# Optimization experiments

Measured on AMD Instinct MI355X. Metric: run time of the kernel, lower is better.

The kernel has to match this reference:

```python
"""Two-layer hybrid decoder trunk with parallel head groups (Hymba-style).

Each layer holds one mixer sub-layer:
  adaLN(c)-modulated RMSNorm -> ONE combined input projection whose columns are
  partitioned into [S5 in | S5 gate | mLSTM in | mLSTM o-gate | mLSTM gate] ->
  S5 head group (64 channel groups of 16, each driving a 64-dim complex diagonal
  state, ZOH, associative scan, GELU + half-GLU) and mLSTM head group (4 heads of
  dim 256, causal conv, headwise q/k/v, exponential input gate, sigmoid forget
  gate, chunkwise-parallel stabilised matrix memory) -> each branch multiplied
  by its SiLU gate path -> concatenation over head groups -> ONE output
  projection -> adaLN-gated residual add. A final RMSNorm closes the trunk.

Inputs:  x (BATCH, SEQ, D_MODEL) float32, c (BATCH, D_MODEL) float32, per-layer
         parameters stacked on a leading DEPTH axis.
Output:  (BATCH, SEQ, D_MODEL).
"""
import math
import jax, jax.numpy as jnp
from jax import lax

D_MODEL = 1024
BATCH = 8
SEQ = 2048
DEPTH = 2

SSM_WIDTH = D_MODEL
MLSTM_WIDTH = D_MODEL
MIX_WIDTH = SSM_WIDTH + MLSTM_WIDTH
SSM_GROUP = 16
SSM_GROUPS = SSM_WIDTH // SSM_GROUP
SSM_STATE = 64
MLSTM_HEADS = 4
MLSTM_HEAD_DIM = MLSTM_WIDTH // MLSTM_HEADS
CONV_WIDTH = 4
MLSTM_CHUNK = 64
IN_COLS = 2 * SSM_WIDTH + 3 * MLSTM_WIDTH
EPS = 1e-6


def rms_norm(x, gain):
    xf = x.astype(jnp.float32)
    y = xf * lax.rsqrt(jnp.mean(xf * xf, axis=-1, keepdims=True) + EPS)
    return y * gain.astype(jnp.float32)


def s5_branch(u, lam_re, lam_im, log_dt, b_re, b_im, c_re, c_im, d_skip, w_glu, b_glu):
    """u: (B, S, SSM_WIDTH) -> (B, S, SSM_WIDTH) float32."""
    bsz, seq, _ = u.shape
    f32 = jnp.float32
    uf = u.astype(f32).reshape(bsz, seq, SSM_GROUPS, SSM_GROUP)
    lam = lax.complex(lam_re.astype(f32), lam_im.astype(f32))
    dt = jnp.exp(log_dt.astype(f32))[:, None]
    a_bar = jnp.exp(lam * dt)
    b_cplx = lax.complex(b_re.astype(f32), b_im.astype(f32))
    b_bar = ((a_bar - 1.0) / lam)[..., None] * b_cplx
    bu = jnp.einsum('bsgc,gpc->bsgp', uf.astype(jnp.complex64), b_bar)
    a_seq = jnp.broadcast_to(a_bar, (1, seq) + a_bar.shape)

    def combine(left, right):
        a_l, b_l = left
        a_r, b_r = right
        return a_r * a_l, a_r * b_l + b_r

    _, states = lax.associative_scan(combine, (a_seq, bu), axis=1)
    c_cplx = lax.complex(c_re.astype(f32), c_im.astype(f32))
    y = jnp.real(jnp.einsum('bsgp,gcp->bsgc', states, c_cplx))
    y = y + d_skip.astype(f32).reshape(SSM_GROUPS, SSM_GROUP) * uf
    y = jax.nn.gelu(y.reshape(bsz, seq, SSM_WIDTH))
    return y * jax.nn.sigmoid(y @ w_glu.astype(f32) + b_glu.astype(f32))


def mlstm_cell(q, k, v, i_pre, log_f):
    """Chunkwise stabilised mLSTM. q,k,v: (B,H,S,Dh); i_pre, log_f: (B,H,S)."""
    bsz, nh, seq, dh = q.shape
    L = MLSTM_CHUNK
    nc = seq // L

    def to_chunks(t):
        t = t.reshape((bsz, nh, nc, L) + t.shape[3:])
        return jnp.moveaxis(t, 2, 0)

    causal = jnp.tril(jnp.ones((L, L), dtype=bool))

    def step(carry, inp):
        c_mat, n_vec, m_prev = carry
        q_, k_, v_, i_, lf = inp
        b = jnp.cumsum(lf, axis=-1)
        b_tot = b[..., -1]
        log_d = jnp.where(causal, b[..., :, None] - b[..., None, :] + i_[..., None, :], -jnp.inf)
        m_inter = b + m_prev[..., None]
        m_t = jnp.maximum(m_inter, jnp.max(log_d, axis=-1))
        w_inter = jnp.exp(m_inter - m_t)
        s = jnp.einsum('bhld,bhsd->bhls', q_, k_) * jnp.exp(log_d - m_t[..., None])
        num = (w_inter[..., None] * jnp.einsum('bhvd,bhld->bhlv', c_mat, q_)
               + jnp.einsum('bhls,bhsv->bhlv', s, v_))
        den = w_inter * jnp.einsum('bhd,bhld->bhl', n_vec, q_) + jnp.sum(s, axis=-1)
        h = num / jnp.maximum(jnp.abs(den), jnp.exp(-m_t))[..., None]
        log_w = b_tot[..., None] - b + i_
        m_next = jnp.maximum(b_tot + m_prev, jnp.max(log_w, axis=-1))
        decay = jnp.exp(b_tot + m_prev - m_next)
        w = jnp.exp(log_w - m_next[..., None])
        c_mat = decay[..., None, None] * c_mat + jnp.einsum('bhs,bhsv,bhsd->bhvd', w, v_, k_)
        n_vec = decay[..., None] * n_vec + jnp.einsum('bhs,bhsd->bhd', w, k_)
        return (c_mat, n_vec, m_next), h

    init = (jnp.zeros((bsz, nh, dh, dh), jnp.float32),
            jnp.zeros((bsz, nh, dh), jnp.float32),
            jnp.zeros((bsz, nh), jnp.float32))
    _, hs = lax.scan(step, init, (to_chunks(q), to_chunks(k), to_chunks(v),
                                  to_chunks(i_pre), to_chunks(log_f)))
    return jnp.moveaxis(hs, 0, 2).reshape(bsz, nh, seq, dh)


def mlstm_branch(xm, o_pre, conv_w, conv_b, wq, wk, wv, w_gates, b_igate, b_fgate, norm_gain, skip):
    """xm, o_pre: (B, S, MLSTM_WIDTH) -> (B, S, MLSTM_WIDTH) float32."""
    bsz, seq, _ = xm.shape
    f32 = jnp.float32
    H, dh = MLSTM_HEADS, MLSTM_HEAD_DIM
    xc = lax.conv_general_dilated(
        xm, conv_w[:, None, :].astype(xm.dtype), window_strides=(1,),
        padding=[(CONV_WIDTH - 1, 0)], dimension_numbers=('NWC', 'WIO', 'NWC'),
        feature_group_count=MLSTM_WIDTH)
    xc = jax.nn.silu(xc.astype(f32) + conv_b.astype(f32))
    xmf = xm.astype(f32)
    q = jnp.einsum('bshd,hde->bshe', xc.reshape(bsz, seq, H, dh), wq.astype(f32))
    k = jnp.einsum('bshd,hde->bshe', xc.reshape(bsz, seq, H, dh), wk.astype(f32)) * (dh ** -0.5)
    v = jnp.einsum('bshd,hde->bshe', xmf.reshape(bsz, seq, H, dh), wv.astype(f32))
    qkv = jnp.concatenate([q.reshape(bsz, seq, -1), k.reshape(bsz, seq, -1),
                           v.reshape(bsz, seq, -1)], axis=-1)
    gates = qkv @ w_gates.astype(f32)
    i_pre = gates[..., :H] + b_igate.astype(f32)
    log_f = jax.nn.log_sigmoid(gates[..., H:] + b_fgate.astype(f32))
    h = mlstm_cell(q.transpose(0, 2, 1, 3), k.transpose(0, 2, 1, 3), v.transpose(0, 2, 1, 3),
                   i_pre.transpose(0, 2, 1), log_f.transpose(0, 2, 1))
    h = h.transpose(0, 2, 1, 3) * jax.nn.sigmoid(o_pre.astype(f32)).reshape(bsz, seq, H, dh)
    mu = jnp.mean(h, axis=-1, keepdims=True)
    var = jnp.mean(jnp.square(h - mu), axis=-1, keepdims=True)
    hn = ((h - mu) * lax.rsqrt(var + EPS)).reshape(bsz, seq, MLSTM_WIDTH) * norm_gain.astype(f32)
    return hn + skip.astype(f32) * xc


def hybrid_layer(x, cond, norm_gain, w_mod, b_mod, w_in,
                 ssm_lambda_re, ssm_lambda_im, ssm_log_dt, ssm_b_re, ssm_b_im, ssm_c_re, ssm_c_im,
                 ssm_d, ssm_w_glu, ssm_b_glu, ssm_out_gain,
                 m_conv_w, m_conv_b, m_wq, m_wk, m_wv, m_w_gates, m_b_igate, m_b_fgate,
                 m_norm_gain, m_skip, w_out):
    mod = jax.nn.silu(cond) @ w_mod + b_mod
    shift, scale, gate = jnp.split(mod.astype(jnp.float32), 3, axis=-1)
    h = (rms_norm(x, norm_gain) * (1.0 + scale[:, None, :]) + shift[:, None, :]).astype(x.dtype)
    proj = h @ w_in
    w = SSM_WIDTH
    ssm_in, ssm_gate, m_in, m_o, m_gate = jnp.split(
        proj, [w, 2 * w, 2 * w + MLSTM_WIDTH, 2 * w + 2 * MLSTM_WIDTH], axis=-1)
    ssm_y = s5_branch(ssm_in, ssm_lambda_re, ssm_lambda_im, ssm_log_dt, ssm_b_re, ssm_b_im,
                      ssm_c_re, ssm_c_im, ssm_d, ssm_w_glu, ssm_b_glu)
    ssm_y = rms_norm(ssm_y, ssm_out_gain) * jax.nn.silu(ssm_gate.astype(jnp.float32))
    m_y = mlstm_branch(m_in, m_o, m_conv_w, m_conv_b, m_wq, m_wk, m_wv, m_w_gates,
                       m_b_igate, m_b_fgate, m_norm_gain, m_skip)
    m_y = m_y * jax.nn.silu(m_gate.astype(jnp.float32))
    mixed = jnp.concatenate([ssm_y, m_y], axis=-1).astype(x.dtype)
    out = mixed @ w_out
    return (x.astype(jnp.float32) + gate[:, None, :] * out.astype(jnp.float32)).astype(x.dtype)


def setup_inputs(seed: int = 0) -> dict:
    key = jax.random.key(seed)
    ks = list(jax.random.split(key, 32))
    ctr = [0]

    def nk():
        ctr[0] += 1
        return ks[ctr[0] - 1]

    def nrm(shape, scale):
        return jax.random.normal(nk(), shape, jnp.float32) * scale

    L, D, W, MW = DEPTH, D_MODEL, SSM_WIDTH, MLSTM_WIDTH
    G, P, Cg = SSM_GROUPS, SSM_STATE, SSM_GROUP
    H, dh = MLSTM_HEADS, MLSTM_HEAD_DIM
    n_idx = jnp.arange(P, dtype=jnp.float32)[None, None, :]
    return {
        "x": nrm((BATCH, SEQ, D), 1.0),
        "c": nrm((BATCH, D), 1.0),
        "norm_gain": 1.0 + nrm((L, D), 0.02),
        "w_mod": nrm((L, D, 3 * D), 0.5 * D ** -0.5),
        "b_mod": nrm((L, 3 * D), 0.02),
        "w_in": nrm((L, D, IN_COLS), D ** -0.5),
        "ssm_lambda_re": -0.5 + nrm((L, G, P), 0.01),
        "ssm_lambda_im": math.pi * n_idx + nrm((L, G, P), 0.01),
        "ssm_log_dt": jax.random.uniform(nk(), (L, G), jnp.float32,
                                         minval=math.log(1e-3), maxval=math.log(1e-1)),
        "ssm_b_re": nrm((L, G, P, Cg), (2 * Cg) ** -0.5),
        "ssm_b_im": nrm((L, G, P, Cg), (2 * Cg) ** -0.5),
        "ssm_c_re": nrm((L, G, Cg, P), 0.5),
        "ssm_c_im": nrm((L, G, Cg, P), 0.5),
        "ssm_d": nrm((L, W), 1.0),
        "ssm_w_glu": nrm((L, W, W), W ** -0.5),
        "ssm_b_glu": nrm((L, W), 0.02),
        "ssm_out_gain": 1.0 + nrm((L, W), 0.02),
        "m_conv_w": nrm((L, CONV_WIDTH, MW), CONV_WIDTH ** -0.5),
        "m_conv_b": nrm((L, MW), 0.02),
        "m_wq": nrm((L, H, dh, dh), dh ** -0.5),
        "m_wk": nrm((L, H, dh, dh), dh ** -0.5),
        "m_wv": nrm((L, H, dh, dh), dh ** -0.5),
        "m_w_gates": nrm((L, 3 * MW, 2 * H), 0.1 * (3 * MW) ** -0.5),
        "m_b_igate": nrm((L, H), 0.1),
        "m_b_fgate": jnp.linspace(3.0, 6.0, H, dtype=jnp.float32)[None, :] + nrm((L, H), 0.1),
        "m_norm_gain": 1.0 + nrm((L, MW), 0.02),
        "m_skip": 1.0 + nrm((L, MW), 0.02),
        "w_out": nrm((L, MIX_WIDTH, D), MIX_WIDTH ** -0.5),
        "final_gain": 1.0 + nrm((D,), 0.02),
    }


def reference(x, c, norm_gain, w_mod, b_mod, w_in,
              ssm_lambda_re, ssm_lambda_im, ssm_log_dt, ssm_b_re, ssm_b_im, ssm_c_re, ssm_c_im,
              ssm_d, ssm_w_glu, ssm_b_glu, ssm_out_gain,
              m_conv_w, m_conv_b, m_wq, m_wk, m_wv, m_w_gates, m_b_igate, m_b_fgate,
              m_norm_gain, m_skip, w_out, final_gain):
    h = x
    for l in range(DEPTH):
        h = hybrid_layer(h, c, norm_gain[l], w_mod[l], b_mod[l], w_in[l],
                         ssm_lambda_re[l], ssm_lambda_im[l], ssm_log_dt[l], ssm_b_re[l], ssm_b_im[l],
                         ssm_c_re[l], ssm_c_im[l], ssm_d[l], ssm_w_glu[l], ssm_b_glu[l], ssm_out_gain[l],
                         m_conv_w[l], m_conv_b[l], m_wq[l], m_wk[l], m_wv[l], m_w_gates[l],
                         m_b_igate[l], m_b_fgate[l], m_norm_gain[l], m_skip[l], w_out[l])
    return rms_norm(h, final_gain).astype(x.dtype)
```

## Files before the change

kernel.hip:

```cpp
#include <hip/hip_runtime.h>
#include <cstdio>
#include <cstdint>
#include <hip/hip_cooperative_groups.h>
namespace cg = cooperative_groups;

#ifndef REPMASK
#define REPMASK 0
#endif
typedef unsigned short bf16_t;
#define DEV __device__ __forceinline__

constexpr int BATCH = 8, SEQ = 2048, DM = 1024, MTOK = BATCH * SEQ;
constexpr int NG = 64, NP = 64, GC = 16, NH = 4, DH = 256, CHUNK = 64, INC = 5120;
constexpr float EPS = 1e-6f;

DEV int opaque_tid() { int t = threadIdx.x; asm volatile("" : "+v"(t)); return t; }
#define TIDH (opaque_tid() & 255)
#define HALF (opaque_tid() >> 8)
DEV float bf2f(bf16_t v) { return __uint_as_float(((unsigned)v) << 16); }
typedef __bf16 bf16n2 __attribute__((ext_vector_type(2)));
typedef float f32n2 __attribute__((ext_vector_type(2)));
DEV bf16_t f2bf(float f) { __bf16 b = (__bf16)f; return __builtin_bit_cast(unsigned short, b); }
DEV unsigned pk2(float lo, float hi) { f32n2 v = {lo, hi}; bf16n2 b = __builtin_convertvector(v, bf16n2); return __builtin_bit_cast(unsigned, b); }
DEV float sigmoidf_(float x) { return 1.f / (1.f + __expf(-x)); }
DEV float siluf_(float x) { return x / (1.f + __expf(-x)); }
DEV float geluf_(float x) { const float t2 = 1.5957691216057308f * (x + 0.044715f * x * x * x); return x / (1.f + __expf(-t2)); }
DEV float logsigmoidf_(float x) { return fminf(x, 0.f) - log1pf(__expf(-fabsf(x))); }

DEV float wave_sum(float v) {
#pragma unroll
    for (int o = 1; o < 64; o <<= 1) v += __shfl_xor(v, o);
    return v;
}
DEV float block_sum256(float v, float* red) {
    v = wave_sum(v);
    __syncthreads();
    if ((TIDH & 63) == 0) red[TIDH >> 6] = v;
    __syncthreads();
    return red[0] + red[1] + red[2] + red[3];
}

DEV void k_mod(int vb, float* ldsf, const float* c, const float* w_mod, const float* b_mod, float* mod) {
    float (*sc)[DM] = (float (*)[DM])ldsf;
    const int l = vb / 12, n = (vb % 12) * 256 + TIDH;
    __syncthreads();
    for (int i = TIDH; i < BATCH * DM; i += 256) sc[i / DM][i % DM] = siluf_(c[i]);
    __syncthreads();
    float acc[BATCH];
#pragma unroll
// ... 532 lines not shown
            gemm_mainloop(shm, c, g.H + (long)brow * DM, g.H, 1 << 20, DM, g.Wt + (long)(4096 + bcol) * DM, DM, 16, acc);
            efr = c.fr; efq = c.fq; asm volatile("" : "+v"(efr), "+v"(efq));
#pragma unroll
            for (int m = 0; m < 8; ++m) {
                SCHED();
                const int row = brow + c.wr * 128 + m * 16 + efr;
#pragma unroll
                for (int n = 0; n < 4; ++n) {
                    const int col = bcol + c.wc * 64 + n * 16 + efq * 4;
                    const uint2 hv = *(const uint2*)(g.HC + (size_t)row * DM + col);
                    f32x4 o;
                    o[0] = bf2f(hv.x & 0xffff) * siluf_(acc[m][n][0]); o[1] = bf2f(hv.x >> 16) * siluf_(acc[m][n][1]);
                    o[2] = bf2f(hv.y & 0xffff) * siluf_(acc[m][n][2]); o[3] = bf2f(hv.y >> 16) * siluf_(acc[m][n][3]);
                    *(uint2*)(g.HC + (size_t)row * DM + col) = pack4(o);
                }
            }
        }
    }
}


namespace g8 {
constexpr int BK = 64, HALFT = 128, HTB = HALFT * BK * 2;
DEV int perm32(int rho) { const int n = rho >> 4, i = rho & 15; return 8 * (i >> 2) + 4 * n + (i & 3); }
struct Unit { const char* A; const char* B; int pm, pn, tag; };
template <class Epi, class Sched>
DEV void gemm_phase(LAS char* lds, const Sched& S, const Epi& E) {
    const int tid = opaque_tid(), wid = __builtin_amdgcn_readfirstlane(tid >> 6), lane = tid & 63, wr = wid >> 2, wc = wid & 3, fr = lane & 15, fq = lane >> 4;
    constexpr int lda = Sched::lda, ldb = Sched::ldb, nt = Sched::K / BK;
    unsigned voffA[2], voffB[2];
#pragma unroll
    for (int i = 0; i < 2; ++i) { int R, C; stage_rc(tid * 16 + i * 8192, R, C); const int Rb = (R & ~31) + perm32(R & 31);
        voffA[i] = (unsigned)(R * lda + C) * 2u; voffB[i] = (unsigned)(Rb * ldb + C) * 2u; asm volatile("" : "+v"(voffA[i]), "+v"(voffB[i])); }
    constexpr size_t kstep = (size_t)(BK * 2), hstepA = (size_t)HALFT * lda * 2, hstepB = (size_t)HALFT * ldb * 2;
    const unsigned ldsw = (unsigned)wid * 1024u;
    const int aoff = lds_byte(wr * 64 + fr, fq * 8), boff = lds_byte(wc * 32 + fr, fq * 8);
#define G8_SA(b, h) (((b) * 2 + (h)) * HTB)
#define G8_SB(b, h) ((4 + (b) * 2 + (h)) * HTB)
#define G8_STAGE(bufoff, gbase, voff) do { _Pragma("unroll") for (int _i = 0; _i < 2; ++_i) \
        __builtin_amdgcn_global_load_lds((const unsigned*)((const char*)(gbase) + (voff)[_i]), (LAS unsigned*)(lds + (bufoff) + ldsw + _i * 8192), 16, 0, 0); } while (0)
#define G8_LDA(dst, b, h) do { _Pragma("unroll") for (int m = 0; m < 4; ++m) _Pragma("unroll") for (int k = 0; k < 2; ++k) dst[m][k] = *(const LAS bf16x8*)(lds + G8_SA(b, h) + aoff + m * 2048 + k * 1024); } while (0)
#define G8_LDB(dst, b, h) do { _Pragma("unroll") for (int n = 0; n < 2; ++n) _Pragma("unroll") for (int k = 0; k < 2; ++k) dst[n][k] = *(const LAS bf16x8*)(lds + G8_SB(b, h) + boff + n * 2048 + k * 1024); } while (0)
#define G8_MMA(ai, bj, At, Bt) do { __builtin_amdgcn_s_setprio(1); _Pragma("unroll") for (int m = 0; m < 4; ++m) _Pragma("unroll") for (int n = 0; n < 2; ++n) _Pragma("unroll") for (int k = 0; k < 2; ++k) \
        acc[ai][bj][m][n] = __builtin_amdgcn_mfma_f32_16x16x32_bf16(Bt[n][k], At[m][k], acc[ai][bj][m][n], 0, 0, 0); __builtin_amdgcn_s_setprio(0); } while (0)
#define G8_WAIT_V(n) asm volatile("s_waitcnt vmcnt(" #n ")" ::: "memory")
#define G8_WAIT_L(n) asm volatile("s_waitcnt lgkmcnt(" #n ")" ::: "memory")
#define G8_BAR __builtin_amdgcn_s_barrier()
#define G8_SCHED __builtin_amdgcn_sched_barrier(0)
    Unit cur, nxt; int ui = 0;
    if (!S.next(0, cur)) return;
    f32x4 acc[2][2][4][2];
#pragma unroll
    for (int a = 0; a < 2; ++a)
#pragma unroll
        for (int b = 0; b < 2; ++b)
#pragma unroll
            for (int m = 0; m < 4; ++m)
#pragma unroll
                for (int n = 0; n < 2; ++n) acc[a][b][m][n] = (f32x4){0.f, 0.f, 0.f, 0.f};
    bf16x8 At[4][2], B0[2][2], B1[2][2];
    const char* cA = cur.A; const char* cB = cur.B;
    G8_STAGE(G8_SB(0, 0), cB, voffB); G8_STAGE(G8_SB(0, 1), cB + hstepB, voffB); G8_STAGE(G8_SA(0, 0), cA, voffA); G8_STAGE(G8_SA(0, 1), cA + hstepA, voffA);
    if (wr == 1) G8_BAR;
    G8_WAIT_V(2); G8_BAR;
    G8_STAGE(G8_SB(1, 0), cB + kstep, voffB); G8_STAGE(G8_SA(1, 0), cA + kstep, voffA); G8_STAGE(G8_SB(1, 1), cB + hstepB + kstep, voffB);
    G8_WAIT_V(6); G8_BAR;
    for (;;) {
        const bool has_next = S.next(ui + 1, nxt);
        const char* nA = has_next ? nxt.A : cA; const char* nB = has_next ? nxt.B : cB;
#pragma nounroll
        for (int t = 0; t < nt; t += 2) {
            const bool last = (t == nt - 2);
            const char* a1 = cA + (size_t)(t + 1) * kstep;
            const char* a2 = last ? nA : cA + (size_t)(t + 2) * kstep; const char* b2 = last ? nB : cB + (size_t)(t + 2) * kstep;
            const char* a3 = a2 + kstep; const char* b3 = b2 + kstep;
            G8_LDB(B0, 0, 0); G8_LDB(B1, 0, 1); G8_SCHED; G8_LDA(At, 0, 0); G8_STAGE(G8_SA(1, 1), a1 + hstepA, voffA);
            G8_WAIT_V(8); G8_WAIT_L(0); G8_BAR; G8_MMA(0, 0, At, B0); G8_MMA(0, 1, At, B1); G8_BAR; G8_SCHED;
            G8_LDA(At, 0, 1); G8_STAGE(G8_SB(0, 0), b2, voffB); G8_STAGE(G8_SB(0, 1), b2 + hstepB, voffB); G8_STAGE(G8_SA(0, 0), a2, voffA);
            G8_WAIT_V(8); G8_WAIT_L(0); G8_BAR; G8_MMA(1, 0, At, B0); G8_MMA(1, 1, At, B1); G8_BAR; G8_SCHED;
            G8_LDB(B0, 1, 0); G8_LDB(B1, 1, 1); G8_SCHED; G8_LDA(At, 1, 0); G8_STAGE(G8_SA(0, 1), a2 + hstepA, voffA);
            G8_WAIT_V(8); G8_WAIT_L(0); G8_BAR; G8_MMA(0, 0, At, B0); G8_MMA(0, 1, At, B1); G8_BAR; G8_SCHED;
            G8_LDA(At, 1, 1); G8_STAGE(G8_SB(1, 0), b3, voffB); G8_STAGE(G8_SB(1, 1), b3 + hstepB, voffB); G8_STAGE(G8_SA(1, 0), a3, voffA);
            G8_WAIT_V(8); G8_WAIT_L(0); G8_BAR; G8_MMA(1, 0, At, B0); G8_MMA(1, 1, At, B1); G8_BAR; G8_SCHED;
        }
        if (wr == 0) G8_BAR;
        E(lds, acc, cur, wr, wc, fr, fq, wid, lane);
        if (!has_next) break;
#pragma unroll
        for (int a = 0; a < 2; ++a)
#pragma unroll
            for (int b = 0; b < 2; ++b)
#pragma unroll
                for (int m = 0; m < 4; ++m)
#pragma unroll
                    for (int n = 0; n < 2; ++n) acc[a][b][m][n] = (f32x4){0.f, 0.f, 0.f, 0.f};
        cur = nxt; cA = nA; cB = nB; ++ui;
        if (wr == 1) G8_BAR;
    }
    G8_WAIT_V(0);
    G8_BAR;
#undef G8_SA
#undef G8_SB
#undef G8_STAGE
#undef G8_LDA
#undef G8_LDB
#undef G8_MMA
#undef G8_WAIT_V
#undef G8_WAIT_L
#undef G8_BAR
#undef G8_SCHED
}
DEV u32x4 pk8(const f32x4 a, const f32x4 b) { return (u32x4){pk2(a[0], a[1]), pk2(a[2], a[3]), pk2(b[0], b[1]), pk2(b[2], b[3])}; }
DEV void un8(const u32x4 v, float* f) { unpack8(make_uint4(v[0], v[1], v[2], v[3]), f); }
#define G8_ROWS_BEGIN _Pragma("unroll") for (int ai = 0; ai < 2; ++ai) _Pragma("unroll") for (int m = 0; m < 4; ++m) { const int rl = 128 * ai + 64 * wr + 16 * m + fr;
#define G8_ROWS_END }

struct SchedG1 { static constexpr int K = 1024, lda = 1024, ldb = 1024; const bf16_t* H; const bf16_t* Wt; int bid, G;
    DEV bool next(int i, Unit& u) const { const int t = bid + i * G; if (t >= 512) return false; int pm, pn; tile_map(t, 8, pm, pn);
        u.pm = pm; u.pn = pn; u.tag = 0; u.A = (const char*)(H + (size_t)pm * 256 * DM); u.B = (const char*)(Wt + (size_t)((pn < 4) ? pn * 256 : 2048 + (pn - 4) * 256) * DM); return true; } };
struct EpiG1 { bf16_t* U; bf16_t* MI;
    DEV void operator()(LAS char*, const f32x4 (&acc)[2][2][4][2], const Unit& u, int wr, int wc, int fr, int fq, int, int) const {
        bf16_t* C = (u.pn < 4) ? U : MI; const int c0 = (u.pn & 3) * 256 + 32 * wc + 8 * fq;
        G8_ROWS_BEGIN bf16_t* rp = C + (size_t)(u.pm * 256 + rl) * DM + c0;
#pragma unroll
            for (int bj = 0; bj < 2; ++bj) *(u32x4*)(rp + 128 * bj) = pk8(acc[ai][bj][m][0], acc[ai][bj][m][1]); G8_ROWS_END } };
struct SchedGlu { static constexpr int K = 1024, lda = 1024, ldb = 1024; const bf16_t* Y; const bf16_t* Wt; int bid, G;
    DEV bool next(int i, Unit& u) const { const int t = bid + i * G; if (t >= 256) return false; int pm, pn; tile_map(t, 4, pm, pn);
        u.pm = pm; u.pn = pn; u.tag = 0; u.A = (const char*)(Y + (size_t)pm * 256 * DM); u.B = (const char*)(Wt + (size_t)pn * 256 * DM); return true; } };
struct EpiGlu { const bf16_t* Y; bf16_t* Z; const float* bias; float* rowss;
    DEV void operator()(LAS char*, const f32x4 (&acc)[2][2][4][2], const Unit& u, int wr, int wc, int fr, int fq, int, int) const {
        const int c0 = u.pn * 256 + 32 * wc + 8 * fq;
        G8_ROWS_BEGIN const size_t ro = (size_t)(u.pm * 256 + rl) * DM + c0; float ss = 0.f;
#pragma unroll
            for (int bj = 0; bj < 2; ++bj) {
                float y8[8]; un8(*(const u32x4*)(Y + ro + 128 * bj), y8);
                const float4 b0 = *(const float4*)(bias + c0 + 128 * bj), b1 = *(const float4*)(bias + c0 + 128 * bj + 4);
                f32x4 o0, o1;
                o0[0] = y8[0] * sigmoidf_(acc[ai][bj][m][0][0] + b0.x); o0[1] = y8[1] * sigmoidf_(acc[ai][bj][m][0][1] + b0.y); o0[2] = y8[2] * sigmoidf_(acc[ai][bj][m][0][2] + b0.z); o0[3] = y8[3] * sigmoidf_(acc[ai][bj][m][0][3] + b0.w);
                o1[0] = y8[4] * sigmoidf_(acc[ai][bj][m][1][0] + b1.x); o1[1] = y8[5] * sigmoidf_(acc[ai][bj][m][1][1] + b1.y); o1[2] = y8[6] * sigmoidf_(acc[ai][bj][m][1][2] + b1.z); o1[3] = y8[7] * sigmoidf_(acc[ai][bj][m][1][3] + b1.w);
                const u32x4 pk = pk8(o0, o1); *(u32x4*)(Z + ro + 128 * bj) = pk;
                float r8[8]; un8(pk, r8);
#pragma unroll
                for (int e = 0; e < 8; ++e) ss += r8[e] * r8[e];
            }
            ss += __shfl_xor(ss, 16); ss += __shfl_xor(ss, 32);
            if (fq == 0) rowss[(size_t)(u.pn * 4 + wc) * MTOK + u.pm * 256 + rl] = ss; G8_ROWS_END } };
struct SchedQkv { static constexpr int K = 256, lda = 1024, ldb = 256; const bf16_t* XC; const bf16_t* MI; const bf16_t* Wt; int bid, G;
    DEV bool next(int i, Unit& u) const { const int t = bid + i * G; if (t >= 768) return false; int pm, pn; tile_map(t, 12, pm, pn);
        u.pm = pm; u.pn = pn; u.tag = 0; u.A = (const char*)(((pn >> 2) == 2 ? MI : XC) + (size_t)pm * 256 * DM + (pn & 3) * 256); u.B = (const char*)(Wt + (size_t)pn * 256 * 256); return true; } };
struct EpiQkv { bf16_t* Q; bf16_t* Kk; bf16_t* V;
    DEV void operator()(LAS char*, const f32x4 (&acc)[2][2][4][2], const Unit& u, int wr, int wc, int fr, int fq, int, int) const {
        const int which = u.pn >> 2; bf16_t* C = sel3(which, Q, Kk, V); const float sc = (which == 1) ? 0.0625f : 1.f;
        const int c0 = (u.pn & 3) * 256 + 32 * wc + 8 * fq;
        G8_ROWS_BEGIN bf16_t* rp = C + (size_t)(u.pm * 256 + rl) * DM + c0;
#pragma unroll
            for (int bj = 0; bj < 2; ++bj) *(u32x4*)(rp + 128 * bj) = pk8(acc[ai][bj][m][0] * sc, acc[ai][bj][m][1] * sc); G8_ROWS_END } };
struct SchedOut { static constexpr int K = 2048, lda = 2048, ldb = 2048; const bf16_t* MX; const bf16_t* Wt; int bid, G;
    DEV bool next(int i, Unit& u) const { const int t = bid + i * G; if (t >= 256) return false; int pm, pn; tile_map(t, 4, pm, pn);
        u.pm = pm; u.pn = pn; u.tag = 0; u.A = (const char*)(MX + (size_t)pm * 256 * 2048); u.B = (const char*)(Wt + (size_t)pn * 256 * 2048); return true; } };
template <bool FINAL>
struct EpiOutN { const float* xin; float* xout; const float* gate; const float* ngain; const float* modn; bf16_t* Hn; float* xss; unsigned* cnt; unsigned* tmo;
    DEV void operator()(LAS char* lds, f32x4 (&acc)[2][2][4][2], const Unit& u, int wr, int wc, int fr, int fq, int wid, int lane) const {
        asm volatile("" : "+v"(fr), "+v"(fq));
        LAS float* red = (LAS float*)(lds + 131072);
        LAS float* rst = (LAS float*)(lds + 131072 + 4096);
        const int c0 = u.pn * 256 + 32 * wc + 8 * fq, bidx = (u.pm * 256) / SEQ; const float* gp = gate + (size_t)bidx * 3 * DM + c0;
        G8_ROWS_BEGIN const size_t ro = (size_t)(u.pm * 256 + rl) * DM + c0; float ss = 0.f;
#pragma unroll
            for (int bj = 0; bj < 2; ++bj)
#pragma unroll
                for (int n = 0; n < 2; ++n) {
                    const float4 xi = *(const float4*)(xin + ro + 128 * bj + 4 * n), g4 = *(const float4*)(gp + 128 * bj + 4 * n);
                    f32x4 o; o[0] = xi.x + g4.x * acc[ai][bj][m][n][0]; o[1] = xi.y + g4.y * acc[ai][bj][m][n][1]; o[2] = xi.z + g4.z * acc[ai][bj][m][n][2]; o[3] = xi.w + g4.w * acc[ai][bj][m][n][3];
                    acc[ai][bj][m][n] = o; ss += (o[0] * o[0] + o[1] * o[1]) + (o[2] * o[2] + o[3] * o[3]);
                    if (!FINAL) *(float4*)(xout + ro + 128 * bj + 4 * n) = make_float4(o[0], o[1], o[2], o[3]); }
            ss += __shfl_xor(ss, 16); ss += __shfl_xor(ss, 32);
            if (fq == 0) red[wid * 128 + 64 * ai + 16 * m + fr] = ss; G8_ROWS_END
        asm volatile("s_waitcnt lgkmcnt(0)" ::: "memory"); __builtin_amdgcn_s_barrier();
        const int tid = wid * 64 + lane;
        if (tid < 256) {
// ... 11 lines not shown
        if (tid < 256) {
            const float* xp = xss + (size_t)(u.pm * 256 + tid) * 4;
            const float t_ = __hip_atomic_load(xp, __ATOMIC_RELAXED, __HIP_MEMORY_SCOPE_AGENT) + __hip_atomic_load(xp + 1, __ATOMIC_RELAXED, __HIP_MEMORY_SCOPE_AGENT)
                           + __hip_atomic_load(xp + 2, __ATOMIC_RELAXED, __HIP_MEMORY_SCOPE_AGENT) + __hip_atomic_load(xp + 3, __ATOMIC_RELAXED, __HIP_MEMORY_SCOPE_AGENT);
            rst[tid] = rsqrtf(t_ * (1.f / DM) + EPS);
        }
        asm volatile("s_waitcnt vmcnt(0) lgkmcnt(0)" ::: "memory"); __builtin_amdgcn_s_barrier();
        const float* shp = modn + (size_t)bidx * 3 * DM + c0;
        G8_ROWS_BEGIN const size_t ro = (size_t)(u.pm * 256 + rl) * DM + c0; const float rs = rst[rl];
#pragma unroll
            for (int bj = 0; bj < 2; ++bj) {
                const float4 g0 = *(const float4*)(ngain + c0 + 128 * bj), g1 = *(const float4*)(ngain + c0 + 128 * bj + 4);
                if (FINAL) {
                    *(float4*)(xout + ro + 128 * bj) = make_float4(acc[ai][bj][m][0][0] * rs * g0.x, acc[ai][bj][m][0][1] * rs * g0.y, acc[ai][bj][m][0][2] * rs * g0.z, acc[ai][bj][m][0][3] * rs * g0.w);
                    *(float4*)(xout + ro + 128 * bj + 4) = make_float4(acc[ai][bj][m][1][0] * rs * g1.x, acc[ai][bj][m][1][1] * rs * g1.y, acc[ai][bj][m][1][2] * rs * g1.z, acc[ai][bj][m][1][3] * rs * g1.w);
                } else {
                    const float4 h0 = *(const float4*)(shp + 128 * bj), h1 = *(const float4*)(shp + 128 * bj + 4), s0 = *(const float4*)(shp + DM + 128 * bj), s1 = *(const float4*)(shp + DM + 128 * bj + 4);
                    f32x4 o0, o1;
                    o0[0] = acc[ai][bj][m][0][0] * rs * g0.x * (1.f + s0.x) + h0.x; o0[1] = acc[ai][bj][m][0][1] * rs * g0.y * (1.f + s0.y) + h0.y; o0[2] = acc[ai][bj][m][0][2] * rs * g0.z * (1.f + s0.z) + h0.z; o0[3] = acc[ai][bj][m][0][3] * rs * g0.w * (1.f + s0.w) + h0.w;
                    o1[0] = acc[ai][bj][m][1][0] * rs * g1.x * (1.f + s1.x) + h1.x; o1[1] = acc[ai][bj][m][1][1] * rs * g1.y * (1.f + s1.y) + h1.y; o1[2] = acc[ai][bj][m][1][2] * rs * g1.z * (1.f + s1.z) + h1.z; o1[3] = acc[ai][bj][m][1][3] * rs * g1.w * (1.f + s1.w) + h1.w;
                    *(u32x4*)(Hn + ro + 128 * bj) = pk8(o0, o1);
                } } G8_ROWS_END
    } };
struct SchedG2s { static constexpr int K = 1024, lda = 1024, ldb = 1024; const bf16_t* H; const bf16_t* Wt; int bid;
    DEV bool next(int i, Unit& u) const { if (i >= 1) return false; int pm, pn; tile_map(bid, 4, pm, pn);
        u.pm = pm; u.pn = pn; u.tag = 0; u.A = (const char*)(H + (size_t)pm * 256 * DM); u.B = (const char*)(Wt + (size_t)(1024 + pn * 256) * DM); return true; } };
struct SchedG2m { static constexpr int K = 1024, lda = 1024, ldb = 1024; const bf16_t* H; const bf16_t* Wt; int bid;
    DEV bool next(int i, Unit& u) const { if (i >= 2) return false; int pm, pn; tile_map(bid, 4, pm, pn);
        u.pm = pm; u.pn = pn; u.tag = i + 1; u.A = (const char*)(H + (size_t)pm * 256 * DM); u.B = (const char*)(Wt + (size_t)((i == 0 ? 3072 : 4096) + pn * 256) * DM); return true; } };
struct EpiG2s { const bf16_t* Z; const float* rstd; const float* og; bf16_t* MX;
    DEV void operator()(LAS char* lds, f32x4 (&acc)[2][2][4][2], const Unit& u, int wr, int wc, int fr, int fq, int wid, int lane) const {
        asm volatile("" : "+v"(fr), "+v"(fq));
        const int c0 = u.pn * 256 + 32 * wc + 8 * fq;
        {
            G8_ROWS_BEGIN const int row = u.pm * 256 + rl; const float rs = rstd[row];
#pragma unroll
                for (int bj = 0; bj < 2; ++bj) {
                    float z8[8]; un8(*(const u32x4*)(Z + (size_t)row * DM + c0 + 128 * bj), z8);
                    const float4 g0 = *(const float4*)(og + c0 + 128 * bj), g1 = *(const float4*)(og + c0 + 128 * bj + 4);
                    f32x4 o0, o1;
                    o0[0] = z8[0] * rs * g0.x * siluf_(acc[ai][bj][m][0][0]); o0[1] = z8[1] * rs * g0.y * siluf_(acc[ai][bj][m][0][1]); o0[2] = z8[2] * rs * g0.z * siluf_(acc[ai][bj][m][0][2]); o0[3] = z8[3] * rs * g0.w * siluf_(acc[ai][bj][m][0][3]);
                    o1[0] = z8[4] * rs * g1.x * siluf_(acc[ai][bj][m][1][0]); o1[1] = z8[5] * rs * g1.y * siluf_(acc[ai][bj][m][1][1]); o1[2] = z8[6] * rs * g1.z * siluf_(acc[ai][bj][m][1][2]); o1[3] = z8[7] * rs * g1.w * siluf_(acc[ai][bj][m][1][3]);
                    *(u32x4*)(MX + (size_t)row * 2048 + c0 + 128 * bj) = pk8(o0, o1); } G8_ROWS_END
        }
    } };
struct EpiG2m { const bf16_t* HC; const bf16_t* XC; const float* ngain; const float* skip; bf16_t* MX;
    DEV void operator()(LAS char* lds, f32x4 (&acc)[2][2][4][2], const Unit& u, int wr, int wc, int fr, int fq, int wid, int lane) const {
        asm volatile("" : "+v"(fr), "+v"(fq));
        const int c0 = u.pn * 256 + 32 * wc + 8 * fq;
        if (u.tag == 1) {
// ... 275 lines not shown
                    bf16x8 bfv[3];
#pragma unroll
                    for (int vt = 0; vt < 3; ++vt) { bfv[vt][0] = wl[kk][vt][0]; bfv[vt][1] = wl[kk][vt][1]; bfv[vt][2] = wl[kk][vt][2]; bfv[vt][3] = wl[kk][vt][3];
                        bfv[vt][4] = wh[kk][vt][0]; bfv[vt][5] = wh[kk][vt][1]; bfv[vt][6] = wh[kk][vt][2]; bfv[vt][7] = wh[kk][vt][3]; }
#pragma unroll
                    for (int i = 0; i < 2; ++i) {
                        bf16x8 af; af[0] = kl[kk][i][0]; af[1] = kl[kk][i][1]; af[2] = kl[kk][i][2]; af[3] = kl[kk][i][3]; af[4] = kh[kk][i][0]; af[5] = kh[kk][i][1]; af[6] = kh[kk][i][2]; af[7] = kh[kk][i][3];
#pragma unroll
                        for (int vt = 0; vt < 3; ++vt) cacc[i][vt] = __builtin_amdgcn_mfma_f32_16x16x32_bf16(af, bfv[vt], cacc[i][vt], 0, 0, 0);
                    }
                }
            }
            __syncthreads();
            if (wid < 4 && !(SKIP & 16)) {
                const f32x4 pm4 = *(const LAS f32x4*)(tp + j * 64 + 16 * tt + 4 * fq);
                const f32x4 bc4 = *(const LAS f32x4*)(tb + j * 64 + 16 * tt + 4 * fq);
#pragma unroll
                for (int vt = 0; vt < 3; ++vt)
#pragma unroll
                    for (int r = 0; r < 4; ++r) nacc[vt][r] += part[(16 * tt + 4 * fq + r) * PRS + 16 * vt + fr];
#pragma unroll
                for (int r = 0; r < 4; ++r) {
                    const float den = __shfl(nacc[2][r], lane & 48);
                    const float inv = 1.f / fmaxf(fabsf(den), __expf(-(bc4[r] + fmaxf(m_prev, pm4[r]))));
                    LAS bf16_t* hrow = (LAS bf16_t*)(shm + HST + (16 * tt + 4 * fq + r) * 80);
                    hrow[fr] = f2bf(nacc[0][r] * inv);
                    hrow[16 + fr] = f2bf(nacc[1][r] * inv);
                }
                asm volatile("s_waitcnt lgkmcnt(0)" ::: "memory");
                {
                    const int rw = 16 * tt + (lane >> 2), pc = lane & 3;
                    const u32x4 hv = *(const LAS u32x4*)(shm + HST + rw * 80 + pc * 16);
                    *(uint4*)(hc + cb + (size_t)rw * DM + vs * 32 + pc * 8) = make_uint4(hv[0], hv[1], hv[2], hv[3]);
                }
            }
#pragma unroll
            for (int i = 0; i < 2; ++i)
#pragma unroll
                for (int vt = 0; vt < 3; ++vt) {
                    u32x2 o; o[0] = pk2(cacc[i][vt][0], cacc[i][vt][1]); o[1] = pk2(cacc[i][vt][2], cacc[i][vt][3]);
                    *(LAS u32x2*)(shm + CB + (16 * vt + fr) * RS + (16 * (2 * wid + i) + 4 * fq) * 2) = o;
                }
            m_prev = btot + mxc;
        }
    }
}

// ... 97 lines not shown
#pragma unroll
        for (int q = 0; q < NQ; ++q) kn[q] = *(const LAS bf16x8*)(kb + (wid + 8 * (Q0 + q) - 2 * sn) * 512);
        wn = *(const bf16x8*)(wsp + (size_t)sn * 64 * 8);
#pragma unroll
        for (int nt = 0; nt < 4; ++nt) sac[nt] = __builtin_amdgcn_mfma_f32_16x16x32_bf16(wcur, bu[nt], sac[nt], 0, 0, 0);
#pragma unroll
        for (int q = 0; q < NQ; ++q)
#pragma unroll
            for (int nt = 0; nt < 4; ++nt) acc[Q0 + q][nt] = __builtin_amdgcn_mfma_f32_16x16x32_bf16(kf[q], bu[nt], acc[Q0 + q][nt], 0, 0, 0);
#pragma unroll
        for (int nt = 0; nt < 4; ++nt) bu[nt] = bn[nt];
#pragma unroll
        for (int q = 0; q < NQ; ++q) kf[q] = kn[q];
        wcur = wn;
    }
}
DEV void s5_phase(LAS char* shm, const bf16_t* Uin, bf16_t* Yout, const char* tab, const float* dskip) {
    const int tid = opaque_tid(), wid = __builtin_amdgcn_readfirstlane(tid >> 6), lane = tid & 63, fr = lane & 15, fq = lane >> 4;
    constexpr int PLANE = 64 * 528, KTL = 2 * PLANE, SL = KTL + 33 * 512, HB = SL + 64 * 528, SRS = 528, HRS = 272, TSEG = HB + 64 * 272;
    const bf16_t* KT = (const bf16_t*)(tab + T_KT_OFF); const bf16_t* WS = (const bf16_t*)(tab + T_WS_OFF); const bf16_t* VV = (const bf16_t*)(tab + T_V_OFF);
    const float2* AL = (const float2*)(tab + T_AL_OFF);
    for (int item = blockIdx.x; item < BATCH * NG; item += gridDim.x) {
        const int xcd_ = item & 7, j_ = (item >> 3) & 31, g = xcd_ * 8 + (j_ & 7), b = (j_ >> 3) + 4 * (item >> 8);
        const bf16_t* Ub = Uin + (size_t)b * SEQ * DM + g * GC;
        bf16_t* Yb = Yout + (size_t)b * SEQ * DM + g * GC;
        __syncthreads();
#pragma unroll
        for (int i = 0; i < 8; ++i) {
            const int idx = tid + 512 * i, tok = idx >> 1, hf = idx & 1;
            const uint4 uv = *(const uint4*)(Ub + (size_t)tok * DM + hf * 8);
            *(LAS u32x4*)(shm + hf * PLANE + (tok >> 5) * 528 + (tok & 31) * 16) = (u32x4){uv.x, uv.y, uv.z, uv.w};
        }
        for (int idx = tid; idx < 33 * 32; idx += 512) {
            const uint4 kv = *(const uint4*)(KT + (size_t)g * KT_G + idx * 8);
            *(LAS u32x4*)(shm + KTL + idx * 16) = (u32x4){kv.x, kv.y, kv.z, kv.w};
        }
        __syncthreads();
        f32x4 acc[4][4], sac[4];
#pragma unroll
        for (int q = 0; q < 4; ++q)
#pragma unroll
            for (int nt = 0; nt < 4; ++nt) acc[q][nt] = (f32x4){0.f, 0.f, 0.f, 0.f};
#pragma unroll
        for (int nt = 0; nt < 4; ++nt) sac[nt] = (f32x4){0.f, 0.f, 0.f, 0.f};
        const bf16_t* wsp = WS + (size_t)g * WS_G + ((size_t)(wid * 16) * 64 + lane) * 8;
        const int h2 = wid >> 1;
        s5_p1_range<4>(shm, 0, h2, wid, fr, fq, wsp, acc, sac);
        s5_p1_range<3>(shm, h2 + 1, 4 + h2, wid, fr, fq, wsp, acc, sac);
        s5_p1_range<2>(shm, 5 + h2, 8 + h2, wid, fr, fq, wsp, acc, sac);
        s5_p1_range<1>(shm, 9 + h2, 12 + h2, wid, fr, fq, wsp, acc, sac);
        if (13 + h2 <= 15) {
            const LAS char* ub = shm + (fq & 1) * PLANE + fr * 528 + (fq >> 1) * 16;
            for (int sp = 13 + h2; sp <= 15; ++sp) {
// ... 43 lines not shown
            bf16x8 hb[4], vn[4];
#pragma unroll
            for (int nt = 0; nt < 4; ++nt) hb[nt] = *(const LAS bf16x8*)(shm + HB + (16 * nt + fr) * HRS + (32 * ks + 8 * fq) * 2);
#pragma unroll
            for (int q = 0; q < 4; ++q) vn[q] = (ks < 3) ? *(const bf16x8*)(vvp + ((size_t)((wid + 8 * q) * 4 + ks + 1) * 64) * 8) : va[q];
#pragma unroll
            for (int q = 0; q < 4; ++q)
#pragma unroll
                for (int nt = 0; nt < 4; ++nt) acc[q][nt] = __builtin_amdgcn_mfma_f32_16x16x32_bf16(va[q], hb[nt], acc[q][nt], 0, 0, 0);
#pragma unroll
            for (int q = 0; q < 4; ++q) va[q] = vn[q];
        }
        const float4 dsk = *(const float4*)(dskip + g * GC + 4 * fq);
#pragma unroll
        for (int q = 0; q < 4; ++q) {
            const int i = wid + 8 * q;
#pragma unroll
            for (int nt = 0; nt < 4; ++nt) {
                const int n = 16 * nt + fr;
                const u32x2 uu = *(const LAS u32x2*)(shm + (fq >> 1) * PLANE + n * 528 + i * 16 + ((4 * fq) & 7) * 2);
                f32x4 o;
                o[0] = geluf_(acc[q][nt][0] + dsk.x * bf2f((bf16_t)(uu[0] & 0xffff))); o[1] = geluf_(acc[q][nt][1] + dsk.y * bf2f((bf16_t)(uu[0] >> 16)));
                o[2] = geluf_(acc[q][nt][2] + dsk.z * bf2f((bf16_t)(uu[1] & 0xffff))); o[3] = geluf_(acc[q][nt][3] + dsk.w * bf2f((bf16_t)(uu[1] >> 16)));
                *(uint2*)(Yb + (size_t)(n * 32 + i) * DM + 4 * fq) = pack4(o);
            }
        }
    }
}


DEV void norm_rows(const float* x, const float* gain, const float* modl, bf16_t* h) {
    const int tid = opaque_tid(), lane = tid & 63, gw = blockIdx.x * 8 + (tid >> 6), NGW = gridDim.x * 8;
    for (int m = gw; m < MTOK; m += NGW) {
        const float4* xr = (const float4*)(x + (size_t)m * DM) + lane;
        float4 v[4]; float ss = 0.f;
#pragma unroll
        for (int j = 0; j < 4; ++j) { v[j] = xr[64 * j]; ss += v[j].x * v[j].x + v[j].y * v[j].y + v[j].z * v[j].z + v[j].w * v[j].w; }
        const float rstd = rsqrtf(wave_sum(ss) * (1.f / DM) + EPS);
        const float* shift = modl + (size_t)(m / SEQ) * 3 * DM; const float* scale = shift + DM;
#pragma unroll
        for (int j = 0; j < 4; ++j) {
            const int n = 4 * lane + 256 * j;
            const float4 g = *(const float4*)(gain + n), sc = *(const float4*)(scale + n), sh = *(const float4*)(shift + n);
            f32x4 o; o[0] = v[j].x * rstd * g.x * (1.f + sc.x) + sh.x; o[1] = v[j].y * rstd * g.y * (1.f + sc.y) + sh.y;
            o[2] = v[j].z * rstd * g.z * (1.f + sc.z) + sh.z; o[3] = v[j].w * rstd * g.w * (1.f + sc.w) + sh.w;
            *(uint2*)(h + (size_t)m * DM + n) = pack4(o);
        }
// ... 486 lines not shown
```

Baseline: 1.251 ms.

## Store S5 input/output in group-major layout and use fast reciprocal

The S5 input U and its GLU input Y move from token-major rows of width 1024 to a group-major layout of [64 groups][tokens][16]. The S5 scan kernel then reads and writes contiguous 32-byte rows per token rather than strided slices of a 2 KB row. The GEMM template gains per-schedule A-operand addressing so the GLU GEMM can read this layout, with its own k and half steps. Separately, sigmoid, SiLU, GELU and the mLSTM normaliser use the hardware approximate reciprocal instead of IEEE division, which costs some precision.

```diff
diff --git a/kernel.hip b/kernel.hip
--- a/kernel.hip
+++ b/kernel.hip
@@ -22,9 +22,9 @@
 typedef float f32n2 __attribute__((ext_vector_type(2)));
 DEV bf16_t f2bf(float f) { __bf16 b = (__bf16)f; return __builtin_bit_cast(unsigned short, b); }
 DEV unsigned pk2(float lo, float hi) { f32n2 v = {lo, hi}; bf16n2 b = __builtin_convertvector(v, bf16n2); return __builtin_bit_cast(unsigned, b); }
-DEV float sigmoidf_(float x) { return 1.f / (1.f + __expf(-x)); }
-DEV float siluf_(float x) { return x / (1.f + __expf(-x)); }
-DEV float geluf_(float x) { const float t2 = 1.5957691216057308f * (x + 0.044715f * x * x * x); return x / (1.f + __expf(-t2)); }
+DEV float sigmoidf_(float x) { return __builtin_amdgcn_rcpf(1.f + __expf(-x)); }
+DEV float siluf_(float x) { return x * __builtin_amdgcn_rcpf(1.f + __expf(-x)); }
+DEV float geluf_(float x) { const float t2 = 1.5957691216057308f * (x + 0.044715f * x * x * x); return x * __builtin_amdgcn_rcpf(1.f + __expf(-t2)); }
 DEV float logsigmoidf_(float x) { return fminf(x, 0.f) - log1pf(__expf(-fabsf(x))); }
 
 DEV float wave_sum(float v) {
@@ -603,6 +603,7 @@
 
 namespace g8 {
 constexpr int BK = 64, HALFT = 128, HTB = HALFT * BK * 2;
+#define G8_A_ROWMAJOR static constexpr size_t kstepA = 128, hstepA = (size_t)128 * lda * 2; static DEV unsigned aoff(int R, int C) { return (unsigned)(R * lda + C) * 2u; }
 DEV int perm32(int rho) { const int n = rho >> 4, i = rho & 15; return 8 * (i >> 2) + 4 * n + (i & 3); }
 struct Unit { const char* A; const char* B; int pm, pn, tag; };
 template <class Epi, class Sched>
@@ -612,8 +613,8 @@
     unsigned voffA[2], voffB[2];
 #pragma unroll
     for (int i = 0; i < 2; ++i) { int R, C; stage_rc(tid * 16 + i * 8192, R, C); const int Rb = (R & ~31) + perm32(R & 31);
-        voffA[i] = (unsigned)(R * lda + C) * 2u; voffB[i] = (unsigned)(Rb * ldb + C) * 2u; asm volatile("" : "+v"(voffA[i]), "+v"(voffB[i])); }
-    constexpr size_t kstep = (size_t)(BK * 2), hstepA = (size_t)HALFT * lda * 2, hstepB = (size_t)HALFT * ldb * 2;
+        voffA[i] = Sched::aoff(R, C); voffB[i] = (unsigned)(Rb * ldb + C) * 2u; asm volatile("" : "+v"(voffA[i]), "+v"(voffB[i])); }
+    constexpr size_t kstep = (size_t)(BK * 2), kstepA = Sched::kstepA, hstepA = Sched::hstepA, hstepB = (size_t)HALFT * ldb * 2;
     const unsigned ldsw = (unsigned)wid * 1024u;
     const int aoff = lds_byte(wr * 64 + fr, fq * 8), boff = lds_byte(wc * 32 + fr, fq * 8);
 #define G8_SA(b, h) (((b) * 2 + (h)) * HTB)
@@ -644,7 +645,7 @@
     G8_STAGE(G8_SB(0, 0), cB, voffB); G8_STAGE(G8_SB(0, 1), cB + hstepB, voffB); G8_STAGE(G8_SA(0, 0), cA, voffA); G8_STAGE(G8_SA(0, 1), cA + hstepA, voffA);
     if (wr == 1) G8_BAR;
     G8_WAIT_V(2); G8_BAR;
-    G8_STAGE(G8_SB(1, 0), cB + kstep, voffB); G8_STAGE(G8_SA(1, 0), cA + kstep, voffA); G8_STAGE(G8_SB(1, 1), cB + hstepB + kstep, voffB);
+    G8_STAGE(G8_SB(1, 0), cB + kstep, voffB); G8_STAGE(G8_SA(1, 0), cA + kstepA, voffA); G8_STAGE(G8_SB(1, 1), cB + hstepB + kstep, voffB);
     G8_WAIT_V(6); G8_BAR;
     for (;;) {
         const bool has_next = S.next(ui + 1, nxt);
@@ -652,9 +653,9 @@
 #pragma nounroll
         for (int t = 0; t < nt; t += 2) {
             const bool last = (t == nt - 2);
-            const char* a1 = cA + (size_t)(t + 1) * kstep;
-            const char* a2 = last ? nA : cA + (size_t)(t + 2) * kstep; const char* b2 = last ? nB : cB + (size_t)(t + 2) * kstep;
-            const char* a3 = a2 + kstep; const char* b3 = b2 + kstep;
+            const char* a1 = cA + (size_t)(t + 1) * kstepA;
+            const char* a2 = last ? nA : cA + (size_t)(t + 2) * kstepA; const char* b2 = last ? nB : cB + (size_t)(t + 2) * kstep;
+            const char* a3 = a2 + kstepA; const char* b3 = b2 + kstep;
             G8_LDB(B0, 0, 0); G8_LDB(B1, 0, 1); G8_SCHED; G8_LDA(At, 0, 0); G8_STAGE(G8_SA(1, 1), a1 + hstepA, voffA);
             G8_WAIT_V(8); G8_WAIT_L(0); G8_BAR; G8_MMA(0, 0, At, B0); G8_MMA(0, 1, At, B1); G8_BAR; G8_SCHED;
             G8_LDA(At, 0, 1); G8_STAGE(G8_SB(0, 0), b2, voffB); G8_STAGE(G8_SB(0, 1), b2 + hstepB, voffB); G8_STAGE(G8_SA(0, 0), a2, voffA);
@@ -696,25 +697,31 @@
 #define G8_ROWS_BEGIN _Pragma("unroll") for (int ai = 0; ai < 2; ++ai) _Pragma("unroll") for (int m = 0; m < 4; ++m) { const int rl = 128 * ai + 64 * wr + 16 * m + fr;
 #define G8_ROWS_END }
 
-struct SchedG1 { static constexpr int K = 1024, lda = 1024, ldb = 1024; const bf16_t* H; const bf16_t* Wt; int bid, G;
+struct SchedG1 { static constexpr int K = 1024, lda = 1024, ldb = 1024; G8_A_ROWMAJOR const bf16_t* H; const bf16_t* Wt; int bid, G;
     DEV bool next(int i, Unit& u) const { const int t = bid + i * G; if (t >= 512) return false; int pm, pn; tile_map(t, 8, pm, pn);
         u.pm = pm; u.pn = pn; u.tag = 0; u.A = (const char*)(H + (size_t)pm * 256 * DM); u.B = (const char*)(Wt + (size_t)((pn < 4) ? pn * 256 : 2048 + (pn - 4) * 256) * DM); return true; } };
 struct EpiG1 { bf16_t* U; bf16_t* MI;
     DEV void operator()(LAS char*, const f32x4 (&acc)[2][2][4][2], const Unit& u, int wr, int wc, int fr, int fq, int, int) const {
-        bf16_t* C = (u.pn < 4) ? U : MI; const int c0 = (u.pn & 3) * 256 + 32 * wc + 8 * fq;
-        G8_ROWS_BEGIN bf16_t* rp = C + (size_t)(u.pm * 256 + rl) * DM + c0;
-#pragma unroll
-            for (int bj = 0; bj < 2; ++bj) *(u32x4*)(rp + 128 * bj) = pk8(acc[ai][bj][m][0], acc[ai][bj][m][1]); G8_ROWS_END } };
-struct SchedGlu { static constexpr int K = 1024, lda = 1024, ldb = 1024; const bf16_t* Y; const bf16_t* Wt; int bid, G;
+        const int c0 = (u.pn & 3) * 256 + 32 * wc + 8 * fq;
+        if (u.pn < 4) {
+            G8_ROWS_BEGIN const int row = u.pm * 256 + rl;
+#pragma unroll
+                for (int bj = 0; bj < 2; ++bj) { const int cc = c0 + 128 * bj; *(u32x4*)(U + (size_t)(cc >> 4) * MTOK * 16 + (size_t)row * 16 + (cc & 15)) = pk8(acc[ai][bj][m][0], acc[ai][bj][m][1]); } G8_ROWS_END
+        } else {
+            G8_ROWS_BEGIN bf16_t* rp = MI + (size_t)(u.pm * 256 + rl) * DM + c0;
+#pragma unroll
+                for (int bj = 0; bj < 2; ++bj) *(u32x4*)(rp + 128 * bj) = pk8(acc[ai][bj][m][0], acc[ai][bj][m][1]); G8_ROWS_END
+        } } };
+struct SchedGlu { static constexpr int K = 1024, lda = 1024, ldb = 1024; static constexpr size_t kstepA = (size_t)4 * MTOK * 32, hstepA = (size_t)128 * 32; static DEV unsigned aoff(int R, int C) { return (unsigned)((C >> 4) * (MTOK * 32) + R * 32 + (C & 15) * 2); } const bf16_t* Y; const bf16_t* Wt; int bid, G;
     DEV bool next(int i, Unit& u) const { const int t = bid + i * G; if (t >= 256) return false; int pm, pn; tile_map(t, 4, pm, pn);
-        u.pm = pm; u.pn = pn; u.tag = 0; u.A = (const char*)(Y + (size_t)pm * 256 * DM); u.B = (const char*)(Wt + (size_t)pn * 256 * DM); return true; } };
+        u.pm = pm; u.pn = pn; u.tag = 0; u.A = (const char*)(Y + (size_t)pm * 256 * 16); u.B = (const char*)(Wt + (size_t)pn * 256 * DM); return true; } };
 struct EpiGlu { const bf16_t* Y; bf16_t* Z; const float* bias; float* rowss;
     DEV void operator()(LAS char*, const f32x4 (&acc)[2][2][4][2], const Unit& u, int wr, int wc, int fr, int fq, int, int) const {
         const int c0 = u.pn * 256 + 32 * wc + 8 * fq;
         G8_ROWS_BEGIN const size_t ro = (size_t)(u.pm * 256 + rl) * DM + c0; float ss = 0.f;
 #pragma unroll
             for (int bj = 0; bj < 2; ++bj) {
-                float y8[8]; un8(*(const u32x4*)(Y + ro + 128 * bj), y8);
+                float y8[8]; { const int cc = c0 + 128 * bj; un8(*(const u32x4*)(Y + (size_t)(cc >> 4) * MTOK * 16 + (size_t)(u.pm * 256 + rl) * 16 + (cc & 15)), y8); }
                 const float4 b0 = *(const float4*)(bias + c0 + 128 * bj), b1 = *(const float4*)(bias + c0 + 128 * bj + 4);
                 f32x4 o0, o1;
                 o0[0] = y8[0] * sigmoidf_(acc[ai][bj][m][0][0] + b0.x); o0[1] = y8[1] * sigmoidf_(acc[ai][bj][m][0][1] + b0.y); o0[2] = y8[2] * sigmoidf_(acc[ai][bj][m][0][2] + b0.z); o0[3] = y8[3] * sigmoidf_(acc[ai][bj][m][0][3] + b0.w);
@@ -726,7 +733,7 @@
             }
             ss += __shfl_xor(ss, 16); ss += __shfl_xor(ss, 32);
             if (fq == 0) rowss[(size_t)(u.pn * 4 + wc) * MTOK + u.pm * 256 + rl] = ss; G8_ROWS_END } };
-struct SchedQkv { static constexpr int K = 256, lda = 1024, ldb = 256; const bf16_t* XC; const bf16_t* MI; const bf16_t* Wt; int bid, G;
+struct SchedQkv { static constexpr int K = 256, lda = 1024, ldb = 256; G8_A_ROWMAJOR const bf16_t* XC; const bf16_t* MI; const bf16_t* Wt; int bid, G;
     DEV bool next(int i, Unit& u) const { const int t = bid + i * G; if (t >= 768) return false; int pm, pn; tile_map(t, 12, pm, pn);
         u.pm = pm; u.pn = pn; u.tag = 0; u.A = (const char*)(((pn >> 2) == 2 ? MI : XC) + (size_t)pm * 256 * DM + (pn & 3) * 256); u.B = (const char*)(Wt + (size_t)pn * 256 * 256); return true; } };
 struct EpiQkv { bf16_t* Q; bf16_t* Kk; bf16_t* V;
@@ -736,7 +743,7 @@
         G8_ROWS_BEGIN bf16_t* rp = C + (size_t)(u.pm * 256 + rl) * DM + c0;
 #pragma unroll
             for (int bj = 0; bj < 2; ++bj) *(u32x4*)(rp + 128 * bj) = pk8(acc[ai][bj][m][0] * sc, acc[ai][bj][m][1] * sc); G8_ROWS_END } };
-struct SchedOut { static constexpr int K = 2048, lda = 2048, ldb = 2048; const bf16_t* MX; const bf16_t* Wt; int bid, G;
+struct SchedOut { static constexpr int K = 2048, lda = 2048, ldb = 2048; G8_A_ROWMAJOR const bf16_t* MX; const bf16_t* Wt; int bid, G;
     DEV bool next(int i, Unit& u) const { const int t = bid + i * G; if (t >= 256) return false; int pm, pn; tile_map(t, 4, pm, pn);
         u.pm = pm; u.pn = pn; u.tag = 0; u.A = (const char*)(MX + (size_t)pm * 256 * 2048); u.B = (const char*)(Wt + (size_t)pn * 256 * 2048); return true; } };
 template <bool FINAL>
@@ -794,10 +801,10 @@
                     *(u32x4*)(Hn + ro + 128 * bj) = pk8(o0, o1);
                 } } G8_ROWS_END
     } };
-struct SchedG2s { static constexpr int K = 1024, lda = 1024, ldb = 1024; const bf16_t* H; const bf16_t* Wt; int bid;
+struct SchedG2s { static constexpr int K = 1024, lda = 1024, ldb = 1024; G8_A_ROWMAJOR const bf16_t* H; const bf16_t* Wt; int bid;
     DEV bool next(int i, Unit& u) const { if (i >= 1) return false; int pm, pn; tile_map(bid, 4, pm, pn);
         u.pm = pm; u.pn = pn; u.tag = 0; u.A = (const char*)(H + (size_t)pm * 256 * DM); u.B = (const char*)(Wt + (size_t)(1024 + pn * 256) * DM); return true; } };
-struct SchedG2m { static constexpr int K = 1024, lda = 1024, ldb = 1024; const bf16_t* H; const bf16_t* Wt; int bid;
+struct SchedG2m { static constexpr int K = 1024, lda = 1024, ldb = 1024; G8_A_ROWMAJOR const bf16_t* H; const bf16_t* Wt; int bid;
     DEV bool next(int i, Unit& u) const { if (i >= 2) return false; int pm, pn; tile_map(bid, 4, pm, pn);
         u.pm = pm; u.pn = pn; u.tag = i + 1; u.A = (const char*)(H + (size_t)pm * 256 * DM); u.B = (const char*)(Wt + (size_t)((i == 0 ? 3072 : 4096) + pn * 256) * DM); return true; } };
 struct EpiG2s { const bf16_t* Z; const float* rstd; const float* og; bf16_t* MX;
@@ -1119,7 +1126,7 @@
 #pragma unroll
                 for (int r = 0; r < 4; ++r) {
                     const float den = __shfl(nacc[2][r], lane & 48);
-                    const float inv = 1.f / fmaxf(fabsf(den), __expf(-(bc4[r] + fmaxf(m_prev, pm4[r]))));
+                    const float inv = __builtin_amdgcn_rcpf(fmaxf(fabsf(den), __expf(-(bc4[r] + fmaxf(m_prev, pm4[r])))));
                     LAS bf16_t* hrow = (LAS bf16_t*)(shm + HST + (16 * tt + 4 * fq + r) * 80);
                     hrow[fr] = f2bf(nacc[0][r] * inv);
                     hrow[16 + fr] = f2bf(nacc[1][r] * inv);
@@ -1263,13 +1270,13 @@
     const float2* AL = (const float2*)(tab + T_AL_OFF);
     for (int item = blockIdx.x; item < BATCH * NG; item += gridDim.x) {
         const int xcd_ = item & 7, j_ = (item >> 3) & 31, g = xcd_ * 8 + (j_ & 7), b = (j_ >> 3) + 4 * (item >> 8);
-        const bf16_t* Ub = Uin + (size_t)b * SEQ * DM + g * GC;
-        bf16_t* Yb = Yout + (size_t)b * SEQ * DM + g * GC;
+        const bf16_t* Ub = Uin + ((size_t)g * MTOK + (size_t)b * SEQ) * 16;
+        bf16_t* Yb = Yout + ((size_t)g * MTOK + (size_t)b * SEQ) * 16;
         __syncthreads();
 #pragma unroll
         for (int i = 0; i < 8; ++i) {
             const int idx = tid + 512 * i, tok = idx >> 1, hf = idx & 1;
-            const uint4 uv = *(const uint4*)(Ub + (size_t)tok * DM + hf * 8);
+            const uint4 uv = *(const uint4*)(Ub + (size_t)tok * 16 + hf * 8);
             *(LAS u32x4*)(shm + hf * PLANE + (tok >> 5) * 528 + (tok & 31) * 16) = (u32x4){uv.x, uv.y, uv.z, uv.w};
         }
         for (int idx = tid; idx < 33 * 32; idx += 512) {
@@ -1359,7 +1366,7 @@
                 f32x4 o;
                 o[0] = geluf_(acc[q][nt][0] + dsk.x * bf2f((bf16_t)(uu[0] & 0xffff))); o[1] = geluf_(acc[q][nt][1] + dsk.y * bf2f((bf16_t)(uu[0] >> 16)));
                 o[2] = geluf_(acc[q][nt][2] + dsk.z * bf2f((bf16_t)(uu[1] & 0xffff))); o[3] = geluf_(acc[q][nt][3] + dsk.w * bf2f((bf16_t)(uu[1] >> 16)));
-                *(uint2*)(Yb + (size_t)(n * 32 + i) * DM + 4 * fq) = pack4(o);
+                *(uint2*)(Yb + (size_t)(n * 32 + i) * 16 + 4 * fq) = pack4(o);
             }
         }
     }
```

After: 1.196 ms. -4.3%, faster.
